# Performance work log

Measured on AMD Instinct MI355X. Metric: run time of the kernel, lower is better.

## Reference

```python
import jax, jax.numpy as jnp
from jax import lax
import numpy as np

D_MODEL = 1024
BATCH = 16
SEQ = 4096
DEPTH = 2
DEC_BATCH = 16
DEC_SEQ = 16
PAST_LEN = 2048

CHUNK = 64
A_WIDTH = 256
A_GROUPS = 4
A_GDIM = A_WIDTH // A_GROUPS
A_CHUNK = 128
B_HEADS = 4
B_DK = 64
B_DV = 64
B_KWIDTH = B_HEADS * B_DK
B_WIDTH = B_HEADS * B_DV
C_HEADS = 8
C_KV_HEADS = 2
C_REP = C_HEADS // C_KV_HEADS
C_HEAD_DIM = 64
C_WIDTH = C_HEADS * C_HEAD_DIM
C_KV_WIDTH = C_KV_HEADS * C_HEAD_DIM
WINDOW = 128
WIN_CHUNKS = WINDOW // CHUNK
CACHE_ROWS = min(WINDOW, PAST_LEN)
ROPE_DIM = C_HEAD_DIM // 4
ROPE_THETA = 500000.0
MIX_WIDTH = A_WIDTH + B_WIDTH + C_WIDTH
IN_SIZES = (A_WIDTH, A_WIDTH, A_WIDTH, B_KWIDTH, B_KWIDTH, B_WIDTH, B_WIDTH, C_WIDTH, C_KV_WIDTH, C_KV_WIDTH, C_WIDTH)
IN_WIDTH = sum(IN_SIZES)
DEEPNORM_ALPHA = (2 * DEPTH) ** 0.25
DEEPNORM_BETA = (8 * DEPTH) ** -0.25
LN_EPS = 1e-5
RMS_EPS = 1e-6


def layer_norm(x, g, b):
    xf = x.astype(jnp.float32)
    mu = xf.mean(-1, keepdims=True)
    var = jnp.square(xf - mu).mean(-1, keepdims=True)
    return ((xf - mu) * lax.rsqrt(var + LN_EPS) * g.astype(jnp.float32) + b.astype(jnp.float32)).astype(x.dtype)


def rope_partial(x, pos):
    half = ROPE_DIM // 2
    inv = jnp.power(jnp.float32(ROPE_THETA), -jnp.arange(0, ROPE_DIM, 2, dtype=jnp.float32) / ROPE_DIM)
    ang = pos.astype(jnp.float32)[:, None] * inv[None, :]
    cos = jnp.cos(ang)[None, :, None, :]
    sin = jnp.sin(ang)[None, :, None, :]
    xr = x[..., :ROPE_DIM].astype(jnp.float32)
    x1, x2 = xr[..., :half], xr[..., half:]
    rot = jnp.concatenate([x1 * cos - x2 * sin, x2 * cos + x1 * sin], axis=-1)
    return jnp.concatenate([rot.astype(x.dtype), x[..., ROPE_DIM:]], axis=-1)


def sgu(u, v, ln_g, ln_b, w_s, b_s):
    B_, T, _ = v.shape
    vn = layer_norm(v, ln_g, ln_b)
    L = min(T, A_CHUNK)
    nc = T // L
    vg = vn.reshape(B_, nc, L, A_GROUPS, A_GDIM)
    idx = jnp.arange(L)
    mask = (idx[None, :] // CHUNK) <= (idx[:, None] // CHUNK)
    ws = jnp.where(mask[None], w_s[:, :L, :L], jnp.zeros((), w_s.dtype))
    mixed = jnp.einsum('gij,bcjgd->bcigd', ws, vg) + b_s[:, :L].T[None, None, :, :, None]
    return u * mixed.reshape(B_, T, A_WIDTH).astype(u.dtype), vn


def hgrn2_block(q, k, v, logf, S):
    L = q.shape[1]
    G = jnp.cumsum(logf, axis=1)
    causal = jnp.tril(jnp.ones((L, L), dtype=bool))
    diff = G[:, :, None] - G[:, None, :]
    decay = jnp.exp(jnp.where(causal[None, :, :, None, None], diff, -jnp.inf))
    A = jnp.einsum('bihk,bjhk,bijhk->bhij', q, k, decay)
    o = jnp.einsum('bhij,bjhv->bihv', A, v) + jnp.einsum('bihk,bhkv->bihv', q * jnp.exp(G), S)
    GL = G[:, -1]
    S_new = jnp.exp(GL)[..., None] * S + jnp.einsum('bjhk,bjhv->bhkv', k * jnp.exp(GL[:, None] - G), v)
    return o, S_new


def hgrn2_scan(q, k, v, logf):
    B_, T, H, _ = q.shape
    nc = T // CHUNK

    def to_chunks(a):
        return a.reshape(B_, nc, CHUNK, H, a.shape[-1]).swapaxes(0, 1)

    def step(S, blk):
        qc, kc, vc, gc = blk
        o, S = hgrn2_block(qc, kc, vc, gc, S)
        return S, o

    S0 = jnp.zeros((B_, H, B_DK, B_DV), jnp.float32)
    S_T, o = lax.scan(step, S0, (to_chunks(q), to_chunks(k), to_chunks(v), to_chunks(logf)))
    return o.swapaxes(0, 1).reshape(B_, T, H, B_DV), S_T


def sink_attention(q, k, v, sinks, key_valid):
    B_, C, Q, H, D = q.shape
    qg = q.reshape(B_, C, Q, C_KV_HEADS, C_REP, D).astype(jnp.float32)
    s = jnp.einsum('bcqgrd,bckgd->bcgrqk', qg, k.astype(jnp.float32)) * (D ** -0.5)
    if key_valid is not None:
        s = jnp.where(key_valid[None, :, None, None, None, :], s, -jnp.inf)
    sink = jnp.broadcast_to(sinks.astype(jnp.float32).reshape(1, 1, C_KV_HEADS, C_REP, 1, 1), s.shape[:-1] + (1,))
    p = jax.nn.softmax(jnp.concatenate([s, sink], axis=-1), axis=-1)[..., :-1]
    o = jnp.einsum('bcgrqk,bckgd->bcqgrd', p, v.astype(jnp.float32))
    return o.reshape(B_, C, Q, H * D)


def swa_prompt(q, k, v, sinks):
    B_, T, H, D = q.shape
    nc = T // CHUNK
    pad = WIN_CHUNKS * CHUNK
    kp = jnp.pad(k, ((0, 0), (pad, 0), (0, 0), (0, 0)))
    vp = jnp.pad(v, ((0, 0), (pad, 0), (0, 0), (0, 0)))

    def band(a):
        return jnp.concatenate([a[:, w * CHUNK: w * CHUNK + T].reshape(B_, nc, CHUNK, C_KV_HEADS, D)
                                for w in range(WIN_CHUNKS + 1)], axis=2)

    valid = (jnp.arange(nc)[:, None] + jnp.arange(WIN_CHUNKS + 1)[None, :]) >= WIN_CHUNKS
    valid = jnp.repeat(valid, CHUNK, axis=1)
    o = sink_attention(q.reshape(B_, nc, CHUNK, H, D), band(kp), band(vp), sinks, valid)
    return o.reshape(B_, T, H * D)


def trunk_layer(x, pos, w_in, ln_v_g, ln_v_b, w_s, b_s, lb, norm_b_g, sinks, w_out, ln_g, ln_b,
                state=None, cache=None):
    B_, T, _ = x.shape
    h = x @ w_in
    split_pts = np.cumsum(IN_SIZES)[:-1].tolist()
    uA, vA, zA, qB, fB, iB, zB, qC, kC, vC, zC = jnp.split(h, split_pts, axis=-1)

    yA, vA_rows = sgu(uA, vA, ln_v_g, ln_v_b, w_s, b_s)
    yA = yA * jax.nn.silu(zA)

    f = lb + (1.0 - lb) * jax.nn.sigmoid(fB.astype(jnp.float32))
    logf = jnp.log(f).reshape(B_, T, B_HEADS, B_DK)
    kh = (1.0 - f).reshape(B_, T, B_HEADS, B_DK)
    qh = jax.nn.silu(qB.astype(jnp.float32)).reshape(B_, T, B_HEADS, B_DK)
    vh = iB.astype(jnp.float32).reshape(B_, T, B_HEADS, B_DV)
    if state is None:
        oB, S_new = hgrn2_scan(qh, kh, vh, logf)
    else:
        oB, S_new = hgrn2_block(qh, kh, vh, logf, state.astype(jnp.float32))
    oB = oB * lax.rsqrt(jnp.mean(jnp.square(oB), axis=-1, keepdims=True) + RMS_EPS) * norm_b_g.astype(jnp.float32)
    yB = oB.reshape(B_, T, B_WIDTH).astype(x.dtype) * jax.nn.silu(zB)

    q = rope_partial(qC.reshape(B_, T, C_HEADS, C_HEAD_DIM), pos)
    k = rope_partial(kC.reshape(B_, T, C_KV_HEADS, C_HEAD_DIM), pos)
    v = vC.reshape(B_, T, C_KV_HEADS, C_HEAD_DIM)
    if cache is None:
        oC = swa_prompt(q, k, v, sinks)
        k_keep, v_keep = k[:, -CACHE_ROWS:], v[:, -CACHE_ROWS:]
    else:
        ck, cv = cache
        k_all = jnp.concatenate([ck.astype(k.dtype), k], axis=1)
        v_all = jnp.concatenate([cv.astype(v.dtype), v], axis=1)
        oC = sink_attention(q[:, None], k_all[:, None], v_all[:, None], sinks, None)[:, 0]
        k_keep, v_keep = k, v
    yC = oC.astype(x.dtype) * jax.nn.silu(zC)

    mix = jnp.concatenate([yA, yB, yC], axis=-1)
    out = layer_norm(DEEPNORM_ALPHA * x + mix @ w_out, ln_g, ln_b)
    return out, vA_rows, S_new.astype(x.dtype), k_keep, v_keep


def setup_inputs(seed: int = 0) -> dict:
    key = jax.random.key(seed)
    ks = jax.random.split(key, 16)
    nrm = jax.random.normal
    f32 = jnp.float32
    return {
        "x_prompt": nrm(ks[0], (BATCH, SEQ, D_MODEL), f32),
        "x_sample": nrm(ks[1], (DEC_BATCH, DEC_SEQ, D_MODEL), f32),
        "cache_k": nrm(ks[2], (DEPTH, DEC_BATCH, CACHE_ROWS, C_KV_HEADS, C_HEAD_DIM), f32),
        "cache_v": nrm(ks[3], (DEPTH, DEC_BATCH, CACHE_ROWS, C_KV_HEADS, C_HEAD_DIM), f32),
        "state_hgrn": 0.5 * nrm(ks[4], (DEPTH, DEC_BATCH, B_HEADS, B_DK, B_DV), f32),
        "w_in": nrm(ks[5], (DEPTH, D_MODEL, IN_WIDTH), f32) * D_MODEL ** -0.5,
        "ln_v_g": 1.0 + 0.02 * nrm(ks[6], (DEPTH, A_WIDTH), f32),
        "ln_v_b": 0.02 * nrm(ks[7], (DEPTH, A_WIDTH), f32),
        "w_s": nrm(ks[8], (DEPTH, A_GROUPS, A_CHUNK, A_CHUNK), f32) * A_CHUNK ** -0.5,
        "b_s": 1.0 + 0.02 * nrm(ks[9], (DEPTH, A_GROUPS, A_CHUNK), f32),
        "lb_param": 0.1 * nrm(ks[10], (DEPTH, B_KWIDTH), f32),
        "norm_b_g": 1.0 + 0.02 * nrm(ks[11], (DEPTH, B_DV), f32),
        "sinks": 0.5 * nrm(ks[12], (DEPTH, C_HEADS), f32),
        "w_out": nrm(ks[13], (DEPTH, MIX_WIDTH, D_MODEL), f32) * (MIX_WIDTH ** -0.5) * DEEPNORM_BETA,
        "ln_g": 1.0 + 0.02 * nrm(ks[14], (DEPTH, D_MODEL), f32),
        "ln_b": 0.02 * nrm(ks[15], (DEPTH, D_MODEL), f32),
    }


def reference(x_prompt, x_sample, cache_k, cache_v, state_hgrn, w_in, ln_v_g, ln_v_b, w_s, b_s,
              lb_param, norm_b_g, sinks, w_out, ln_g, ln_b):
    lb_soft = jax.nn.softmax(lb_param.astype(jnp.float32), axis=0)
    lbs = jnp.cumsum(lb_soft, axis=0) - lb_soft[0]
    pos_p = jnp.arange(x_prompt.shape[1], dtype=jnp.int32)
    pos_s = PAST_LEN + jnp.arange(x_sample.shape[1], dtype=jnp.int32)
    yp, ys = x_prompt, x_sample
    kp_l, vp_l, Sp_l, ks_l, vs_l, Ss_l, va_l = [], [], [], [], [], [], []
    for l in range(DEPTH):
        yp, _, Sp, kp, vp = trunk_layer(yp, pos_p, w_in[l], ln_v_g[l], ln_v_b[l], w_s[l], b_s[l], lbs[l],
                                        norm_b_g[l], sinks[l], w_out[l], ln_g[l], ln_b[l])
        ys, va, Ss, kk, vv = trunk_layer(ys, pos_s, w_in[l], ln_v_g[l], ln_v_b[l], w_s[l], b_s[l], lbs[l],
                                         norm_b_g[l], sinks[l], w_out[l], ln_g[l], ln_b[l],
                                         state=state_hgrn[l], cache=(cache_k[l], cache_v[l]))
        kp_l.append(kp); vp_l.append(vp); Sp_l.append(Sp)
        ks_l.append(kk); vs_l.append(vv); Ss_l.append(Ss); va_l.append(va)
    return (yp, ys, jnp.stack(kp_l), jnp.stack(vp_l), jnp.stack(Sp_l),
            jnp.stack(ks_l), jnp.stack(vs_l), jnp.stack(Ss_l), jnp.stack(va_l))
```

## Files before the change

### kernel.hip

```cpp
#include <hip/hip_runtime.h>
#include <hip/hip_cooperative_groups.h>
#ifndef REP_PRO
#define REP_PRO 1
#endif
#ifndef REP_G1
#define REP_G1 1
#endif
#ifndef REP_MIXA
#define REP_MIXA 1
#endif
#ifndef REP_SCAN
#define REP_SCAN 1
#endif
#ifndef REP_HOUT
#define REP_HOUT 1
#endif
#ifndef REP_G2
#define REP_G2 1
#endif
#ifndef REP_LN
#define REP_LN 1
#endif
#include <cstdio>
#include <cmath>
// ... 22 lines not shown
constexpr size_t WS_MIX = WS_H + (size_t)MTOT * INW * 2;
constexpr size_t WS_UT = WS_MIX + (size_t)MTOT * MIXW * 2;
constexpr size_t WS_SB = WS_UT + (size_t)NUNIT * 4 * 4096 * 4;
constexpr size_t WS_DEC = WS_SB + (size_t)NUNIT * 4 * 4096 * 2;
constexpr size_t WS_WSB = WS_DEC + (size_t)NUNIT * 4 * 64 * 4;
constexpr size_t WS_RT = WS_WSB + 2ull * 4 * 128 * 128 * 2;
constexpr size_t WS_KVS = WS_RT + 4112ull * 8 * 8;
constexpr size_t WS_LB = WS_KVS + 2ull * 16 * 144 * 256 * 2;
constexpr size_t WS_BAR = WS_LB + 2ull * 256 * 4;
constexpr size_t WS_END = WS_BAR + 16384;

constexpr size_t O_YP = 0;
constexpr size_t O_YS = O_YP + (size_t)NTOKP * DM;
constexpr size_t O_KP = O_YS + (size_t)NTOKS * DM;
constexpr size_t O_VP = O_KP + 2ull * 16 * 128 * 128;
constexpr size_t O_HP = O_VP + 2ull * 16 * 128 * 128;
constexpr size_t O_KS = O_HP + 2ull * 16 * 4 * 4096;
constexpr size_t O_VS = O_KS + 2ull * 16 * 16 * 128;
constexpr size_t O_HS = O_VS + 2ull * 16 * 16 * 128;
constexpr size_t O_SV = O_HS + 2ull * 16 * 4 * 4096;

struct Params {
    const float* x_prompt; const float* x_sample; const float* cache_k; const float* cache_v; const float* state_hgrn;
    const float* w_in; const float* ln_v_g; const float* ln_v_b; const float* w_s; const float* b_s; const float* lb_param;
    const float* norm_b_g; const float* sinks; const float* w_out; const float* ln_g; const float* ln_b;
    float* out; unsigned char* ws;
    float inv[8];
};

extern __shared__ __attribute__((aligned(16))) unsigned char shm[];

DI unsigned cvt_pk_bf16(float lo, float hi) { unsigned r; asm volatile("v_cvt_pk_bf16_f32 %0, %1, %2" : "=v"(r) : "v"(lo), "v"(hi)); return r; }
DI u16 f2bf(float x) { return (u16)(cvt_pk_bf16(x, 0.f) & 0xffffu); }
DI size_t hidx(size_t row, int col) { return (size_t)(col >> 8) * ((size_t)MTOT * 256) + row * 256 + (size_t)(col & 255); }
DI float bf2f(u16 v) { return __uint_as_float(((unsigned)v) << 16); }
DI unsigned f2h(float x) { return (unsigned)__builtin_bit_cast(u16, (_Float16)x); }
DI float h2f(u16 b) { return (float)__builtin_bit_cast(_Float16, b); }
DI float bflo(unsigned w) { return __uint_as_float(w << 16); }
DI float bfhi(unsigned w) { return __uint_as_float(w & 0xffff0000u); }
DI float silu_f(float x) { return x * __builtin_amdgcn_rcpf(1.f + __expf(-x)); }
DI float wave_sum(float v) {
#pragma unroll
    for (int o = 1; o < 64; o <<= 1) v += __shfl_xor(v, o);
    return v;
}
DI int tid_opaque() { int t = threadIdx.x; asm volatile("" : "+v"(t)); return t; }
DI s16x4 tr_read4(const u16* p) { return __builtin_amdgcn_ds_read_tr16_b64_v4i16((__attribute__((address_space(3))) s16x4*)p); }
#define MFMA16(a, b, c) __builtin_amdgcn_mfma_f32_16x16x32_bf16((a), (b), (c), 0, 0, 0)


#define XB_TMO      128
#define XB_XCNT(j)  (256  + 64 * (j))
#define XB_XSUB(j)  (1280 + 64 * (j))
#define XB_XGEN(j)  (2304 + 64 * (j))
#define XB_TOP      3328
#define XB_TOPGEN   3392
#define XCD_BAR_WORDS 3456
#define XB_SPIN_CAP (1u << 22)
#define LAS __attribute__((address_space(3)))
DI unsigned xb_ld(unsigned* p) { return __hip_atomic_load(p, __ATOMIC_RELAXED, __HIP_MEMORY_SCOPE_AGENT); }
DI unsigned xb_add(unsigned* p, unsigned v) { return __hip_atomic_fetch_add(p, v, __ATOMIC_RELAXED, __HIP_MEMORY_SCOPE_AGENT); }
DI unsigned xb_xcc_id() { return (unsigned)__builtin_amdgcn_s_getreg((3 << 11) | 20) & 0xFu; }
#define XB_SPIN(cond, bar) do { unsigned _sp = 0; while (cond) { __builtin_amdgcn_s_sleep(1); \
    if ((++_sp & 255u) == 0u) { if (xb_ld(&(bar)[XB_TMO])) break; if (_sp > XB_SPIN_CAP) { atomicAdd(&(bar)[XB_TMO], 1u); break; } } } } while (0)
struct XcdBarrier { unsigned* bar; unsigned x; volatile LAS unsigned* st; };
DI XcdBarrier xcd_barrier_post(unsigned* bar, volatile LAS unsigned* st) {
    XcdBarrier b; b.bar = bar; b.x = xb_xcc_id(); b.st = st;
// ... 145 lines not shown

struct EpiIn {
    unsigned char* ws; float* out; int l;
    DI void operator()(const f32x4 (&acc)[2][2][4][2], int brow, int bcol, int wr, int wc, int fr, int fq) const {
        int ll = l; asm volatile("" : "+s"(ll));
        u16* H = (u16*)(ws + WS_H); const float* RT = (const float*)(ws + WS_RT);
        float* okp = out + O_KP + (size_t)ll * 16 * 128 * 128; float* ovp = out + O_VP + (size_t)ll * 16 * 128 * 128;
        float* oks = out + O_KS + (size_t)ll * 16 * 16 * 128; float* ovs = out + O_VS + (size_t)ll * 16 * 16 * 128;
        u16* KVS = (u16*)(ws + WS_KVS) + (size_t)ll * 16 * 144 * 256;
        int type[2];
#pragma unroll
        for (int bj = 0; bj < 2; ++bj) {
            const int cb = bcol + bj * HALF; int ty;
            if (cb < C_ZA) ty = 0; else if (cb < C_FB) ty = 1; else if (cb < C_IB) ty = 5; else if (cb < C_ZB) ty = 0; else if (cb < C_QC) ty = 1;
            else if (cb < C_KC) ty = 2; else if (cb == C_KC) ty = 3; else if (cb == C_VC) ty = 4; else ty = 1;
            type[bj] = ty;
        }
        const int cin = wc * 32 + fq * 8;
        f32x4 lbv[2][2];
#pragma unroll
        for (int bj = 0; bj < 2; ++bj) {
            lbv[bj][0] = (f32x4){0.f, 0.f, 0.f, 0.f}; lbv[bj][1] = (f32x4){0.f, 0.f, 0.f, 0.f};
            if (type[bj] == 5) { const float* lbp = (const float*)(ws + WS_LB) + ll * 256 + (bcol + bj * HALF - C_FB) + cin; lbv[bj][0] = *(const f32x4*)lbp; lbv[bj][1] = *(const f32x4*)(lbp + 4); }
        }
#pragma unroll
        for (int ai = 0; ai < 2; ++ai)
#pragma unroll
            for (int m = 0; m < 4; ++m) {
                const int row = brow + ai * HALF + wr * 64 + m * 16 + fr;
                int posidx, kvo = -1; float* ko = nullptr; float* vo = nullptr; u16* kvs = nullptr;
                if (row < NTOKP) { const int b = row >> 12, t = row & 4095; posidx = t;
                    if (t >= SEQ - 128) { kvo = (b * 128 + (t - (SEQ - 128))) * 128; ko = okp; vo = ovp; } }
                else { const int s = row - NTOKP, sb = s >> 4, st = s & 15; posidx = 4096 + st; kvo = (sb * 16 + st) * 128; ko = oks; vo = ovs; kvs = KVS + (size_t)(sb * 144 + 128 + st) * 256; }
#pragma unroll
                for (int bj = 0; bj < 2; ++bj) {
                    const int cb = bcol + bj * HALF, ty = type[bj];
                    f32x4 v0 = acc[ai][bj][m][0], v1 = acc[ai][bj][m][1];
                    if (ty == 1) {
#pragma unroll
                        for (int j = 0; j < 4; ++j) { v0[j] = silu_f(v0[j]); v1[j] = silu_f(v1[j]); }
                    } else if (ty == 5) {
                        const f32x4 l0 = lbv[bj][0], l1 = lbv[bj][1];
#pragma unroll
                        for (int j = 0; j < 4; ++j) {
                            const float t0 = __expf(-v0[j]), t1 = __expf(-v1[j]);
                            const float s0 = __builtin_amdgcn_rcpf(1.f + t0), s1 = __builtin_amdgcn_rcpf(1.f + t1);
                            const float k0 = (1.f - l0[j]) * t0 * s0, k1 = (1.f - l1[j]) * t1 * s1;
                            const float f0 = l0[j] + (1.f - l0[j]) * s0, f1 = l1[j] + (1.f - l1[j]) * s1;
                            v0[j] = (k0 <= 0.5f) ? k0 : -f0; v1[j] = (k1 <= 0.5f) ? k1 : -f1;
                        }
                    } else if (ty == 2 || ty == 3) {
                        if ((wc & 1) == 0) {
                            const f32x4 c0 = *(const f32x4*)(RT + (size_t)posidx * 16), c1 = *(const f32x4*)(RT + (size_t)posidx * 16 + 4), c2 = *(const f32x4*)(RT + (size_t)posidx * 16 + 8), c3 = *(const f32x4*)(RT + (size_t)posidx * 16 + 12);
                            const float cs[8] = {c0[0], c0[2], c1[0], c1[2], c2[0], c2[2], c3[0], c3[2]}, sn[8] = {c0[1], c0[3], c1[1], c1[3], c2[1], c2[3], c3[1], c3[3]};
#pragma unroll
                            for (int e = 0; e < 8; ++e) {
                                const float mine = (e < 4) ? v0[e & 3] : v1[e & 3];
                                const float pv = __shfl_xor(mine, 16);
                                const float rot = (fq == 0) ? (mine * cs[e] - pv * sn[e]) : (mine * cs[e] + pv * sn[e]);
                                const float res = (fq < 2) ? rot : mine;
                                if (e < 4) v0[e & 3] = res; else v1[e & 3] = res;
                            }
                        }
                        if (ty == 3) { if (kvo >= 0) { *(f32x4*)(ko + kvo + cin) = v0; *(f32x4*)(ko + kvo + cin + 4) = v1; } }
                        else { v0 = v0 * 0.18033688011112042f; v1 = v1 * 0.18033688011112042f; }
                    } else if (ty == 4) { if (kvo >= 0) { *(f32x4*)(vo + kvo + cin) = v0; *(f32x4*)(vo + kvo + cin + 4) = v1; } }
                    u32x4 w; w.x = cvt_pk_bf16(v0[0], v0[1]); w.y = cvt_pk_bf16(v0[2], v0[3]); w.z = cvt_pk_bf16(v1[0], v1[1]); w.w = cvt_pk_bf16(v1[2], v1[3]);
                    if (ty == 5) {
                        w.x = f2h(v0[0]) | (f2h(v0[1]) << 16); w.y = f2h(v0[2]) | (f2h(v0[3]) << 16); w.z = f2h(v1[0]) | (f2h(v1[1]) << 16); w.w = f2h(v1[2]) | (f2h(v1[3]) << 16);
                    }
                    __builtin_nontemporal_store(w, (u32x4*)(H + hidx((size_t)row, cb + cin)));
                    if ((ty == 3 || ty == 4) && kvs) *(u32x4*)(kvs + (cb + cin - C_KC)) = w;
                }
                asm volatile("" ::: "memory");
            }
    }
};
struct EpiOut {
    unsigned char* ws;
    DI void operator()(const f32x4 (&acc)[2][2][4][2], int brow, int bcol, int wr, int wc, int fr, int fq) const {
        size_t zo = WS_H; asm volatile("" : "+s"(zo));
        u16* Z = (u16*)(ws + zo); const u16* XB = (const u16*)(ws + zo - WS_H + WS_XB);
        u32x4 xw[2][4][2];
#pragma unroll
        for (int ai = 0; ai < 2; ++ai)
#pragma unroll
            for (int m = 0; m < 4; ++m)
#pragma unroll
                for (int bj = 0; bj < 2; ++bj)
                    xw[ai][m][bj] = *(const u32x4*)(XB + (size_t)(brow + ai * HALF + wr * 64 + m * 16 + fr) * DM + bcol + bj * HALF + wc * 32 + fq * 8);
#pragma unroll
        for (int ai = 0; ai < 2; ++ai)
#pragma unroll
            for (int m = 0; m < 4; ++m) {
                const int row = brow + ai * HALF + wr * 64 + m * 16 + fr;
#pragma unroll
                for (int bj = 0; bj < 2; ++bj) {
                    const int col0 = bcol + bj * HALF + wc * 32 + fq * 8;
                    const u32x4 x4 = xw[ai][m][bj];
                    f32x4 v0 = acc[ai][bj][m][0], v1 = acc[ai][bj][m][1];
                    v0[0] += ALPHA * bflo(x4.x); v0[1] += ALPHA * bfhi(x4.x); v0[2] += ALPHA * bflo(x4.y); v0[3] += ALPHA * bfhi(x4.y);
                    v1[0] += ALPHA * bflo(x4.z); v1[1] += ALPHA * bfhi(x4.z); v1[2] += ALPHA * bflo(x4.w); v1[3] += ALPHA * bfhi(x4.w);
                    u32x4 w; w.x = cvt_pk_bf16(v0[0], v0[1]); w.y = cvt_pk_bf16(v0[2], v0[3]); w.z = cvt_pk_bf16(v1[0], v1[1]); w.w = cvt_pk_bf16(v1[2], v1[3]);
                    __builtin_nontemporal_store(w, (u32x4*)(Z + (size_t)row * DM + col0));
// ... 168 lines not shown
#pragma unroll
            for (int dt = 0; dt < 4; ++dt) {
                const u16* vr = Vl + (32 * s2 + 4 * fq + (fr >> 2)) * VROW + dt * 16 + 4 * (fr & 3);
                const s16x4 lo = tr_read4(vr), hi = tr_read4(vr + 16 * VROW);
                const bf16x8 a = __builtin_shufflevector(lo, hi, 0, 1, 2, 3, 4, 5, 6, 7);
                o[dt][0] = MFMA16(a, pb[0][s2], o[dt][0]); o[dt][1] = MFMA16(a, pb[1][s2], o[dt][1]);
            }
        }
#pragma unroll
        for (int qt = 0; qt < 2; ++qt) {
            const int q = q0 + qt * 16 + fr;
            if (q < nq) {
#pragma unroll
                for (int dt = 0; dt < 4; ++dt) {
                    const int d = dt * 16 + fq * 4;
                    const u32x2 z2 = zw[qt][dt];
                    const f32x4 ov = o[dt][qt] * inv_den[qt];
                    u32x2 w; w.x = cvt_pk_bf16(ov[0] * bflo(z2.x), ov[1] * bfhi(z2.x)); w.y = cvt_pk_bf16(ov[2] * bflo(z2.y), ov[3] * bfhi(z2.y));
                    *(u32x2*)(Out + (size_t)q * ostride + r * 64 + d) = w;
                }
            }
        }
    }
    __syncthreads();
}

DI void attn_run(const Params& p, int l, int run) {
    unsigned char* ws = p.ws;
    const u16* H = (const u16*)(ws + WS_H); u16* MIX = (u16*)(ws + WS_MIX);
    u16* Kl = (u16*)shm; u16* Vl = Kl + 4 * 64 * VROW;
    const int tid = tid_opaque(), wid = __builtin_amdgcn_readfirstlane(tid >> 6), lane = tid & 63, fr = lane & 15, fq = lane >> 4;
    const int r = wid >> 1, q0 = (wid & 1) * 32;
    const int b = run >> 4, g = (run >> 3) & 1, c0 = (run & 7) * 8;
    const size_t rb = (size_t)b * SEQ;
    u16* Mb = MIX + (size_t)b * SEQ * MIXW;
    const int lkey = tid >> 3, ld0 = (tid & 7) * 8;
    const float sink = p.sinks[l * 8 + g * 4 + r] * 1.4426950408889634f;
    {
        u32x4 kv3[3], vv3[3];
#pragma unroll
        for (int i = 0; i < 3; ++i) {
            const int ch = c0 - 2 + i;
            kv3[i] = (u32x4){0u, 0u, 0u, 0u}; vv3[i] = (u32x4){0u, 0u, 0u, 0u};
            if (ch >= 0) { const size_t rr = rb + ch * 64 + lkey; kv3[i] = *(const u32x4*)(H + hidx(rr, C_KC + g * 64 + ld0)); vv3[i] = *(const u32x4*)(H + hidx(rr, C_VC + g * 64 + ld0)); }
        }
#pragma unroll
        for (int i = 0; i < 3; ++i) {
            const int ch = c0 - 2 + i;
            if (ch >= 0) { *(u32x4*)(Kl + ((ch & 3) * 64 + lkey) * VROW + ld0) = kv3[i]; *(u32x4*)(Vl + ((ch & 3) * 64 + lkey) * VROW + ld0) = vv3[i]; }
        }
    }
    bf16x8 bq[2][2];
#pragma unroll
    for (int qt = 0; qt < 2; ++qt)
#pragma unroll
        for (int ks = 0; ks < 2; ++ks) bq[qt][ks] = *(const bf16x8*)(H + hidx(rb + c0 * 64 + q0 + qt * 16 + fr, C_QC + g * 256 + r * 64 + ks * 32 + fq * 8));
    __syncthreads();
#pragma unroll 1
    for (int u = 0; u < 8; ++u) {
        const int c = c0 + u;
        const int nch = min(c + 1, 3), cf = c - nch + 1, nkt = nch * 4;
        u32x4 kn = {0u, 0u, 0u, 0u}, vn = {0u, 0u, 0u, 0u}; bf16x8 bqn[2][2];
        if (u < 7) {
            const size_t rr = rb + (c + 1) * 64 + lkey;
            kn = *(const u32x4*)(H + hidx(rr, C_KC + g * 64 + ld0)); vn = *(const u32x4*)(H + hidx(rr, C_VC + g * 64 + ld0));
#pragma unroll
            for (int qt = 0; qt < 2; ++qt)
#pragma unroll
                for (int ks = 0; ks < 2; ++ks) bqn[qt][ks] = *(const bf16x8*)(H + hidx(rb + (c + 1) * 64 + q0 + qt * 16 + fr, C_QC + g * 256 + r * 64 + ks * 32 + fq * 8));
        } else {
#pragma unroll
            for (int qt = 0; qt < 2; ++qt)
#pragma unroll
                for (int ks = 0; ks < 2; ++ks) bqn[qt][ks] = bq[qt][ks];
        }
        u32x2 zw[2][4];
#pragma unroll
        for (int qt = 0; qt < 2; ++qt)
#pragma unroll
            for (int dt = 0; dt < 4; ++dt) zw[qt][dt] = *(const u32x2*)(H + hidx(rb + c * 64 + q0 + qt * 16 + fr, C_ZC + g * 256 + r * 64 + dt * 16 + fq * 4));
        f32x4 st[12][2];
#pragma unroll
        for (int kt = 0; kt < 12; ++kt) {
            st[kt][0] = (f32x4){0.f, 0.f, 0.f, 0.f}; st[kt][1] = (f32x4){0.f, 0.f, 0.f, 0.f};
            if (kt < nkt) {
                const int row = (((cf + (kt >> 2)) & 3) * 64 + (kt & 3) * 16 + fr);
                const bf16x8 a0 = *(const bf16x8*)(Kl + row * VROW + fq * 8), a1 = *(const bf16x8*)(Kl + row * VROW + 32 + fq * 8);
#pragma unroll
                for (int qt = 0; qt < 2; ++qt) { st[kt][qt] = MFMA16(a0, bq[qt][0], st[kt][qt]); st[kt][qt] = MFMA16(a1, bq[qt][1], st[kt][qt]); }
            }
        }
        float inv_den[2];
        bf16x8 pb[2][6];
#pragma unroll
        for (int qt = 0; qt < 2; ++qt) {
            float mx = sink;
#pragma unroll
            for (int kt = 0; kt < 12; ++kt) if (kt < nkt) {
#pragma unroll
                for (int j = 0; j < 4; ++j) mx = fmaxf(mx, st[kt][qt][j]);
            }
            mx = fmaxf(mx, __shfl_xor(mx, 16)); mx = fmaxf(mx, __shfl_xor(mx, 32));
            float sum = 0.f;
#pragma unroll
            for (int kt = 0; kt < 12; ++kt) {
                if (kt < nkt) {
#pragma unroll
                    for (int j = 0; j < 4; ++j) { const float e = __builtin_amdgcn_exp2f(st[kt][qt][j] - mx); st[kt][qt][j] = e; sum += e; }
                }
            }
            sum += __shfl_xor(sum, 16); sum += __shfl_xor(sum, 32);
            inv_den[qt] = 1.f / (sum + __builtin_amdgcn_exp2f(sink - mx));
#pragma unroll
// ... 23 lines not shown
            u16* orow = Mb + (size_t)(c * 64 + q0 + qt * 16 + fr) * MIXW + 512 + g * 256 + r * 64;
#pragma unroll
            for (int dt = 0; dt < 4; ++dt) {
                const u32x2 z2 = zw[qt][dt];
                const f32x4 ov = o[dt][qt] * inv_den[qt];
                u32x2 w; w.x = cvt_pk_bf16(ov[0] * bflo(z2.x), ov[1] * bfhi(z2.x)); w.y = cvt_pk_bf16(ov[2] * bflo(z2.y), ov[3] * bfhi(z2.y));
                *(u32x2*)(orow + dt * 16 + fq * 4) = w;
            }
        }
        if (u < 7) {
            *(u32x4*)(Kl + (((c + 1) & 3) * 64 + lkey) * VROW + ld0) = kn; *(u32x4*)(Vl + (((c + 1) & 3) * 64 + lkey) * VROW + ld0) = vn;
        }
#pragma unroll
        for (int qt = 0; qt < 2; ++qt)
#pragma unroll
            for (int ks = 0; ks < 2; ++ks) bq[qt][ks] = bqn[qt][ks];
        __syncthreads();
    }
}

constexpr int VS2 = 272;
DI void sgu_prompt_unit(const Params& p, int l, int unit) {
    unsigned char* ws = p.ws;
    const u16* H = (const u16*)(ws + WS_H); u16* MIX = (u16*)(ws + WS_MIX);
    const u16* WSB = (const u16*)(ws + WS_WSB) + (size_t)l * 4 * 128 * 128;
    u16* vn = (u16*)shm;
    const int tid = tid_opaque(), wid = __builtin_amdgcn_readfirstlane(tid >> 6), lane = tid & 63, fr = lane & 15, fq = lane >> 4;
    const int T0 = unit * 128;
    const int g = wid >> 1, ih = wid & 1;
    const int nks = ih ? 4 : 2;
    const int tok = wid * 16 + (lane >> 2), part = lane & 3;
    u32x4 vraw[8];
#pragma unroll
    for (int j = 0; j < 8; ++j) vraw[j] = *(const u32x4*)(H + hidx((size_t)(T0 + tok), C_VA + j * 32 + part * 8));
    bf16x8 wf[4][4];
#pragma unroll
    for (int ks = 0; ks < 4; ++ks) if (ks < nks) {
#pragma unroll
        for (int mm = 0; mm < 4; ++mm) wf[ks][mm] = *(const bf16x8*)(WSB + ((size_t)g * 128 + (ih * 4 + mm) * 16 + fr) * 128 + ks * 32 + fq * 8);
    }
    {
        float s = 0.f, s2 = 0.f;
#pragma unroll
        for (int j = 0; j < 8; ++j) {
            const u32x4 w = vraw[j];
            const float x0 = bflo(w.x), x1 = bfhi(w.x), x2 = bflo(w.y), x3 = bfhi(w.y), x4 = bflo(w.z), x5 = bfhi(w.z), x6 = bflo(w.w), x7 = bfhi(w.w);
            s += ((x0 + x1) + (x2 + x3)) + ((x4 + x5) + (x6 + x7));
            s2 += ((x0 * x0 + x1 * x1) + (x2 * x2 + x3 * x3)) + ((x4 * x4 + x5 * x5) + (x6 * x6 + x7 * x7));
        }
        s += __shfl_xor(s, 1); s += __shfl_xor(s, 2); s2 += __shfl_xor(s2, 1); s2 += __shfl_xor(s2, 2);
        const float mu = s * (1.f / 256.f);
        const float var = fmaxf(s2 * (1.f / 256.f) - mu * mu, 0.f);
        const float rs = rsqrtf(var + 1e-5f);
#pragma unroll
        for (int j = 0; j < 8; ++j) {
            const int ch = j * 32 + part * 8;
            const f32x4 g0 = *(const f32x4*)(p.ln_v_g + l * 256 + ch), g1 = *(const f32x4*)(p.ln_v_g + l * 256 + ch + 4);
            const f32x4 b0 = *(const f32x4*)(p.ln_v_b + l * 256 + ch), b1 = *(const f32x4*)(p.ln_v_b + l * 256 + ch + 4);
            const u32x4 w = vraw[j];
            u32x4 o;
            o.x = cvt_pk_bf16((bflo(w.x) - mu) * rs * g0[0] + b0[0], (bfhi(w.x) - mu) * rs * g0[1] + b0[1]);
            o.y = cvt_pk_bf16((bflo(w.y) - mu) * rs * g0[2] + b0[2], (bfhi(w.y) - mu) * rs * g0[3] + b0[3]);
            o.z = cvt_pk_bf16((bflo(w.z) - mu) * rs * g1[0] + b1[0], (bfhi(w.z) - mu) * rs * g1[1] + b1[1]);
            o.w = cvt_pk_bf16((bflo(w.w) - mu) * rs * g1[2] + b1[2], (bfhi(w.w) - mu) * rs * g1[3] + b1[3]);
            *(u32x4*)(vn + tok * VS2 + ch) = o;
        }
    }
    __syncthreads();
    {
        u32x2 uw[4][4], zw[4][4];
#pragma unroll
        for (int mm = 0; mm < 4; ++mm) {
            const size_t rowH = (size_t)(T0 + (ih * 4 + mm) * 16 + fr);
#pragma unroll
            for (int n = 0; n < 4; ++n) { const int ch = g * 64 + n * 16 + fq * 4; uw[mm][n] = *(const u32x2*)(H + hidx(rowH, C_UA + ch)); zw[mm][n] = *(const u32x2*)(H + hidx(rowH, C_ZA + ch)); }
        }
        f32x4 acc[4][4];
#pragma unroll
        for (int mm = 0; mm < 4; ++mm)
#pragma unroll
            for (int n = 0; n < 4; ++n) acc[mm][n] = (f32x4){0.f, 0.f, 0.f, 0.f};
#pragma unroll
        for (int ks = 0; ks < 4; ++ks) if (ks < nks) {
            bf16x8 af[4];
#pragma unroll
            for (int n = 0; n < 4; ++n) {
                const u16* vr = vn + (ks * 32 + fq * 8 + (fr >> 2)) * VS2 + g * 64 + n * 16 + 4 * (fr & 3);
                const s16x4 lo = tr_read4(vr), hi = tr_read4(vr + 4 * VS2);
                af[n] = __builtin_shufflevector(lo, hi, 0, 1, 2, 3, 4, 5, 6, 7);
            }
#pragma unroll
            for (int mm = 0; mm < 4; ++mm)
#pragma unroll
                for (int n = 0; n < 4; ++n) acc[mm][n] = MFMA16(af[n], wf[ks][mm], acc[mm][n]);
        }
#pragma unroll
        for (int mm = 0; mm < 4; ++mm) {
            const int i = (ih * 4 + mm) * 16 + fr;
            const float bias = p.b_s[(l * 4 + g) * 128 + i];
            const size_t rowM = (size_t)(T0 + i) * MIXW;
#pragma unroll
            for (int n = 0; n < 4; ++n) {
                const int ch = g * 64 + n * 16 + fq * 4;
                const u32x2 u2 = uw[mm][n], z2 = zw[mm][n];
                const f32x4 a = acc[mm][n];
                u32x2 w;
                w.x = cvt_pk_bf16((a[0] + bias) * bflo(u2.x) * bflo(z2.x), (a[1] + bias) * bfhi(u2.x) * bfhi(z2.x));
                w.y = cvt_pk_bf16((a[2] + bias) * bflo(u2.y) * bflo(z2.y), (a[3] + bias) * bfhi(u2.y) * bfhi(z2.y));
                *(u32x2*)(MIX + rowM + ch) = w;
            }
        }
    }
    __syncthreads();
}

DI void sgu_sample_unit(const Params& p, int l, int b) {
    unsigned char* ws = p.ws;
    const u16* H = (const u16*)(ws + WS_H); u16* MIX = (u16*)(ws + WS_MIX);
    float* vn = (float*)shm;
    const int tid = tid_opaque(), wid = __builtin_amdgcn_readfirstlane(tid >> 6), lane = tid & 63;
    const int T0 = NTOKP + b * 16;
    const f32x4 g = *(const f32x4*)(p.ln_v_g + l * 256 + lane * 4), bb = *(const f32x4*)(p.ln_v_b + l * 256 + lane * 4);
    for (int tt = 0; tt < 2; ++tt) {
        const int tok = wid * 2 + tt;
        const u32x2 w = *(const u32x2*)(H + hidx((size_t)(T0 + tok), C_VA + lane * 4));
        float x0 = bflo(w.x), x1 = bfhi(w.x), x2 = bflo(w.y), x3 = bfhi(w.y);
        const float mu = wave_sum((x0 + x1) + (x2 + x3)) * (1.f / 256.f);
        x0 -= mu; x1 -= mu; x2 -= mu; x3 -= mu;
        const float var = wave_sum((x0 * x0 + x1 * x1) + (x2 * x2 + x3 * x3)) * (1.f / 256.f);
        const float rs = rsqrtf(var + 1e-5f);
        f32x4 o; o[0] = x0 * rs * g[0] + bb[0]; o[1] = x1 * rs * g[1] + bb[1]; o[2] = x2 * rs * g[2] + bb[2]; o[3] = x3 * rs * g[3] + bb[3];
        *(f32x4*)(vn + tok * 256 + lane * 4) = o;
        *(f32x4*)(p.out + O_SV + ((size_t)(l * 16 + b) * 16 + tok) * 256 + lane * 4) = o;
    }
    __syncthreads();
    for (int e = 0; e < 8; ++e) {
        const int o = tid + 512 * e, i = o >> 8, ch = o & 255, g4 = ch >> 6;
        const float* wrow = p.w_s + ((size_t)(l * 4 + g4) * 128 + i) * 128;
        float s = p.b_s[(l * 4 + g4) * 128 + i];
        for (int j = 0; j < 16; ++j) s += wrow[j] * vn[j * 256 + ch];
        const size_t rowH = (size_t)(T0 + i);
        MIX[(size_t)(T0 + i) * MIXW + ch] = f2bf(s * bf2f(H[hidx(rowH, C_UA + ch)]) * bf2f(H[hidx(rowH, C_ZA + ch)]));
    }
    __syncthreads();
}

constexpr int HS = 72;
struct HgIn { u32x4 fb[4], q[4], v[4]; };
template <bool NEEDQ>
DI void hg_load(HgIn& x, const u16* __restrict__ H, int u, int hh, int half, int lane) {
    const int T0 = (u < NCH) ? u * 64 : NTOKP + (u - NCH) * 16, len = (u < NCH) ? 64 : 16;
#pragma unroll
    for (int i = 0; i < 4; ++i) {
        const int idx = half * 64 + lane + i * 128, j = idx >> 3, c8 = idx & 7;
        x.fb[i] = (u32x4){0u, 0u, 0u, 0u}; x.v[i] = (u32x4){0u, 0u, 0u, 0u}; x.q[i] = (u32x4){0u, 0u, 0u, 0u};
        if (j < len) {
            const size_t rr = (size_t)(T0 + j); const int cc = hh * 64 + c8 * 8;
            x.fb[i] = *(const u32x4*)(H + hidx(rr, C_FB + cc)); x.v[i] = *(const u32x4*)(H + hidx(rr, C_IB + cc));
            if (NEEDQ) x.q[i] = *(const u32x4*)(H + hidx(rr, C_QB + cc));
        }
    }
}
DI void hgrn_local_body(const Params& p, int l, int u, const HgIn& x) {
    unsigned char* ws = p.ws;
    u16* UT = (u16*)(ws + WS_UT); float* DEC = (float*)(ws + WS_DEC);
    const float* LB = (const float*)(ws + WS_LB) + l * 256;
    const int tid = tid_opaque(), wid = __builtin_amdgcn_readfirstlane(tid >> 6), lane = tid & 63, fr = lane & 15, fq = lane >> 4;
    const int hh = wid >> 1, half = wid & 1;
    const int len = (u < NCH) ? 64 : 16;
    u16* vN = (u16*)shm + hh * (3 * 64 * HS);
    u16* kT = vN + 64 * HS;
    u16* fN = kT + 64 * HS;
    float* tot = (float*)(shm + 4 * 3 * 64 * HS * 2);
#pragma unroll
    for (int i = 0; i < 4; ++i) { const int idx = half * 64 + lane + i * 128, j = idx >> 3, c8 = idx & 7; *(u32x4*)(vN + j * HS + c8 * 8) = x.v[i]; *(u32x4*)(fN + j * HS + c8 * 8) = x.fb[i]; }
    __syncthreads();
    const float lb = LB[hh * 64 + lane];
    float fg[32], kk[32];
    float own = 1.f;
#pragma unroll
    for (int jj = 0; jj < 32; ++jj) {
        const int j = half * 32 + jj;
        const float gv = h2f(fN[j * HS + lane]);
        const float kv = (gv >= 0.f) ? gv : 1.f + gv, fv = (gv >= 0.f) ? 1.f - gv : -gv;
        fg[jj] = fv; kk[jj] = kv; own *= fv;
    }
    tot[(hh * 2 + half) * 64 + lane] = own;
    __syncthreads();
    {
        const float other = tot[(hh * 2 + (1 - half)) * 64 + lane];
        float s = half ? 1.f : other;
        unsigned pk[16];
// ... 98 lines not shown
}

DI void hgrn_out_body(const Params& p, int l, int u, const HgIn& x) {
    unsigned char* ws = p.ws;
    const u16* H = (const u16*)(ws + WS_H); u16* MIX = (u16*)(ws + WS_MIX);
    const u16* SBUF = (const u16*)(ws + WS_SB);
    const float* LB = (const float*)(ws + WS_LB) + l * 256;
    const int tid = tid_opaque(), wid = __builtin_amdgcn_readfirstlane(tid >> 6), lane = tid & 63, fr = lane & 15, fq = lane >> 4;
    const int hh = wid >> 1, half = wid & 1;
    const int T0 = (u < NCH) ? u * 64 : NTOKP + (u - NCH) * 16, len = (u < NCH) ? 64 : 16;
    u16* vN = (u16*)shm + hh * (4 * 64 * HS);
    u16* kh = vN + 64 * HS;
    u16* qh = kh + 64 * HS;
    u16* qt = qh + 64 * HS;
    float* tot = (float*)(shm + 4 * 4 * 64 * HS * 2);
#pragma unroll
    for (int i = 0; i < 4; ++i) {
        const int idx = half * 64 + lane + i * 128, j = idx >> 3, c8 = idx & 7;
        *(u32x4*)(vN + j * HS + c8 * 8) = x.v[i]; *(u32x4*)(kh + j * HS + c8 * 8) = x.fb[i]; *(u32x4*)(qh + j * HS + c8 * 8) = x.q[i];
    }
    bf16x8 sfr[2][4];
    {
        const u16* Sg = SBUF + ((size_t)u * 4 + hh) * 4096;
#pragma unroll
        for (int ks = 0; ks < 2; ++ks)
#pragma unroll
            for (int vt = 0; vt < 4; ++vt) sfr[ks][vt] = *(const bf16x8*)(Sg + (vt * 16 + fr) * 64 + ks * 32 + fq * 8);
    }
    u32x2 zw[2][4];
#pragma unroll
    for (int ii = 0; ii < 2; ++ii) {
        const int i = min((half * 2 + ii) * 16 + fr, len - 1);
#pragma unroll
        for (int vt = 0; vt < 4; ++vt) zw[ii][vt] = *(const u32x2*)(H + hidx((size_t)(T0 + i), C_ZB + hh * 64 + vt * 16 + fq * 4));
    }
    __syncthreads();
    const float lb = LB[hh * 64 + lane];
    float fg[32], kk[32];
    float own = 1.f;
#pragma unroll
    for (int jj = 0; jj < 32; ++jj) {
        const int j = half * 32 + jj;
        const float gv = h2f(kh[j * HS + lane]);
        const float kv = (gv >= 0.f) ? gv : 1.f + gv, fv = (gv >= 0.f) ? 1.f - gv : -gv;
        own *= fv; fg[jj] = fv; kk[jj] = kv;
    }
    tot[(hh * 2 + half) * 64 + lane] = own;
    float qhv[32];
    if (half) {
        float D = 1.f;
#pragma unroll
        for (int jj = 0; jj < 32; ++jj) {
            const int j = 32 + jj;
            D *= fg[jj];
            const float qv = bf2f(qh[j * HS + lane]) * D;
            qhv[jj] = qv;
            kh[j * HS + lane] = f2bf(kk[jj] * __builtin_amdgcn_rcpf(D));
            qh[j * HS + lane] = f2bf(qv);
        }
    } else {
        float R = 1.f;
#pragma unroll
        for (int jj = 31; jj >= 0; --jj) {
            const int j = jj;
            const float qv = bf2f(qh[j * HS + lane]) * __builtin_amdgcn_rcpf(R);
            qhv[jj] = qv;
            kh[j * HS + lane] = f2bf(kk[jj] * R);
// ... 152 lines not shown
        }
    }
}

DI void phase_mix_a(const Params& p, int l) {
    unsigned char* ws = p.ws;
    const u16* H = (const u16*)(ws + WS_H); u16* MIX = (u16*)(ws + WS_MIX);
    constexpr int N_AT = 256, N_HL = NCH, N_SG = 512;
    const int G = gridDim.x;
    int w = blockIdx.x;
    for (; w < N_AT; w += G) attn_run(p, l, w);
    asm volatile("" ::: "memory");
    for (; w < N_AT + N_HL / 4; w += G) hgrn_local_run(p, l, (w - N_AT) * 4, 4);
    asm volatile("" ::: "memory");
    for (; w < N_AT + N_HL / 4 + N_SG; w += G) sgu_prompt_unit(p, l, w - N_AT - N_HL / 4);
}

DI void phase_mix_b(const Params& p, int l) {
    unsigned char* ws = p.ws;
    const u16* H = (const u16*)(ws + WS_H); u16* MIX = (u16*)(ws + WS_MIX);
    const u16* KVS = (const u16*)(ws + WS_KVS) + (size_t)l * 16 * 144 * 256;
    constexpr int N_HO = NCH / 4 + 16, N_HL = 16, N_AS = 32, N_SS = 16;
    const int G = gridDim.x;
    int w = blockIdx.x;
    for (; w < N_HO; w += G) { if (w < NCH / 4) hgrn_out_run(p, l, w * 4, 4); else hgrn_out_run(p, l, NCH + (w - NCH / 4), 1); }
    asm volatile("" ::: "memory");
    for (; w < N_HO + N_HL; w += G) hgrn_local_run(p, l, NCH + (w - N_HO), 1);
    asm volatile("" ::: "memory");
    for (; w < N_HO + N_HL + N_AS; w += G) {
        const int r = w - (N_HO + N_HL);
        const int g = r & 1, b = r >> 1;
        const size_t Tq = (size_t)NTOKP + b * 16;
        const u16* kv = KVS + (size_t)b * 144 * 256;
        attn_unit(H + hidx(Tq, C_QC + g * 256), 256, 16, kv + g * 64, kv + 128 + g * 64, 256, 144,
                  H + hidx(Tq, C_ZC + g * 256), 256, MIX + Tq * MIXW + 512 + g * 256, MIXW, p.sinks + l * 8 + g * 4);
    }
    asm volatile("" ::: "memory");
    for (; w < N_HO + N_HL + N_AS + N_SS; w += G) sgu_sample_unit(p, l, w - (N_HO + N_HL + N_AS));
}

__global__ void __launch_bounds__(512, 2) fwd_megakernel(Params p) {
    cg::grid_group grid = cg::this_grid();
    unsigned char* ws = p.ws;
    volatile LAS unsigned* st = (volatile LAS unsigned*)((LAS unsigned char*)shm + (LDS_BYTES - 16));
    if (threadIdx.x == 0) { st[0] = 0u; st[1] = 0u; }
    __syncthreads();
    XcdBarrier xb = xcd_barrier_post((unsigned*)(ws + WS_BAR), st);
    for (int rep = 0; rep < REP_PRO; ++rep) { phase_prologue(p); if (rep + 1 < REP_PRO) xcd_barrier(xb); }
    grid.sync();
    const int G = gridDim.x, wg = blockIdx.x;
#pragma unroll 1
    for (int l = 0; l < 2; ++l) {
#pragma unroll 1
        for (int rep = 0; rep < REP_G1; ++rep) {
            EpiIn e; e.ws = ws; e.out = p.out; e.l = l;
            #ifndef G1_WGM
#define G1_WGM 8
#endif
            StaticOrder so; so.init(NTOKP / BM, INW / BM, G, wg, 0, G1_WGM);
            gemm_phase((const u16*)(ws + WS_XB), (const u16*)(ws + WS_WTIN) + (size_t)l * INW * DM, so, e);
            xcd_barrier(xb);
        }
#pragma unroll 1
        for (int rep = 0; rep < REP_MIXA; ++rep) { phase_mix_a(p, l); xcd_barrier(xb); }
#pragma unroll 1
        for (int rep = 0; rep < REP_SCAN; ++rep) {
            if (wg < 12) {
                EpiIn e; e.ws = ws; e.out = p.out; e.l = l;
// ... 53 lines not shown
```

Measured before the change: 1.856 ms.

## Store input-projection buffer H row-major instead of 256-column panels

```diff
diff --git a/kernel.hip b/kernel.hip
--- a/kernel.hip
+++ b/kernel.hip
@@ -78,7 +78,6 @@
 
 DI unsigned cvt_pk_bf16(float lo, float hi) { unsigned r; asm volatile("v_cvt_pk_bf16_f32 %0, %1, %2" : "=v"(r) : "v"(lo), "v"(hi)); return r; }
 DI u16 f2bf(float x) { return (u16)(cvt_pk_bf16(x, 0.f) & 0xffffu); }
-DI size_t hidx(size_t row, int col) { return (size_t)(col >> 8) * ((size_t)MTOT * 256) + row * 256 + (size_t)(col & 255); }
 DI float bf2f(u16 v) { return __uint_as_float(((unsigned)v) << 16); }
 DI unsigned f2h(float x) { return (unsigned)__builtin_bit_cast(u16, (_Float16)x); }
 DI float h2f(u16 b) { return (float)__builtin_bit_cast(_Float16, b); }
@@ -290,6 +289,7 @@
                 if (row < NTOKP) { const int b = row >> 12, t = row & 4095; posidx = t;
                     if (t >= SEQ - 128) { kvo = (b * 128 + (t - (SEQ - 128))) * 128; ko = okp; vo = ovp; } }
                 else { const int s = row - NTOKP, sb = s >> 4, st = s & 15; posidx = 4096 + st; kvo = (sb * 16 + st) * 128; ko = oks; vo = ovs; kvs = KVS + (size_t)(sb * 144 + 128 + st) * 256; }
+                u16* hrow = H + (size_t)row * INW;
 #pragma unroll
                 for (int bj = 0; bj < 2; ++bj) {
                     const int cb = bcol + bj * HALF, ty = type[bj];
@@ -327,7 +327,7 @@
                     if (ty == 5) {
                         w.x = f2h(v0[0]) | (f2h(v0[1]) << 16); w.y = f2h(v0[2]) | (f2h(v0[3]) << 16); w.z = f2h(v1[0]) | (f2h(v1[1]) << 16); w.w = f2h(v1[2]) | (f2h(v1[3]) << 16);
                     }
-                    __builtin_nontemporal_store(w, (u32x4*)(H + hidx((size_t)row, cb + cin)));
+                    __builtin_nontemporal_store(w, (u32x4*)(hrow + cb + cin));
                     if ((ty == 3 || ty == 4) && kvs) *(u32x4*)(kvs + (cb + cin - C_KC)) = w;
                 }
                 asm volatile("" ::: "memory");
@@ -562,7 +562,7 @@
     const int tid = tid_opaque(), wid = __builtin_amdgcn_readfirstlane(tid >> 6), lane = tid & 63, fr = lane & 15, fq = lane >> 4;
     const int r = wid >> 1, q0 = (wid & 1) * 32;
     const int b = run >> 4, g = (run >> 3) & 1, c0 = (run & 7) * 8;
-    const size_t rb = (size_t)b * SEQ;
+    const u16* Hb = H + (size_t)b * SEQ * INW;
     u16* Mb = MIX + (size_t)b * SEQ * MIXW;
     const int lkey = tid >> 3, ld0 = (tid & 7) * 8;
     const float sink = p.sinks[l * 8 + g * 4 + r] * 1.4426950408889634f;
@@ -572,7 +572,7 @@
         for (int i = 0; i < 3; ++i) {
             const int ch = c0 - 2 + i;
             kv3[i] = (u32x4){0u, 0u, 0u, 0u}; vv3[i] = (u32x4){0u, 0u, 0u, 0u};
-            if (ch >= 0) { const size_t rr = rb + ch * 64 + lkey; kv3[i] = *(const u32x4*)(H + hidx(rr, C_KC + g * 64 + ld0)); vv3[i] = *(const u32x4*)(H + hidx(rr, C_VC + g * 64 + ld0)); }
+            if (ch >= 0) { const u16* srow = Hb + (size_t)(ch * 64 + lkey) * INW; kv3[i] = *(const u32x4*)(srow + C_KC + g * 64 + ld0); vv3[i] = *(const u32x4*)(srow + C_VC + g * 64 + ld0); }
         }
 #pragma unroll
         for (int i = 0; i < 3; ++i) {
@@ -584,7 +584,7 @@
 #pragma unroll
     for (int qt = 0; qt < 2; ++qt)
 #pragma unroll
-        for (int ks = 0; ks < 2; ++ks) bq[qt][ks] = *(const bf16x8*)(H + hidx(rb + c0 * 64 + q0 + qt * 16 + fr, C_QC + g * 256 + r * 64 + ks * 32 + fq * 8));
+        for (int ks = 0; ks < 2; ++ks) bq[qt][ks] = *(const bf16x8*)(Hb + (size_t)(c0 * 64 + q0 + qt * 16 + fr) * INW + C_QC + g * 256 + r * 64 + ks * 32 + fq * 8);
     __syncthreads();
 #pragma unroll 1
     for (int u = 0; u < 8; ++u) {
@@ -592,12 +592,12 @@
         const int nch = min(c + 1, 3), cf = c - nch + 1, nkt = nch * 4;
         u32x4 kn = {0u, 0u, 0u, 0u}, vn = {0u, 0u, 0u, 0u}; bf16x8 bqn[2][2];
         if (u < 7) {
-            const size_t rr = rb + (c + 1) * 64 + lkey;
-            kn = *(const u32x4*)(H + hidx(rr, C_KC + g * 64 + ld0)); vn = *(const u32x4*)(H + hidx(rr, C_VC + g * 64 + ld0));
+            const u16* srow = Hb + (size_t)((c + 1) * 64 + lkey) * INW;
+            kn = *(const u32x4*)(srow + C_KC + g * 64 + ld0); vn = *(const u32x4*)(srow + C_VC + g * 64 + ld0);
 #pragma unroll
             for (int qt = 0; qt < 2; ++qt)
 #pragma unroll
-                for (int ks = 0; ks < 2; ++ks) bqn[qt][ks] = *(const bf16x8*)(H + hidx(rb + (c + 1) * 64 + q0 + qt * 16 + fr, C_QC + g * 256 + r * 64 + ks * 32 + fq * 8));
+                for (int ks = 0; ks < 2; ++ks) bqn[qt][ks] = *(const bf16x8*)(Hb + (size_t)((c + 1) * 64 + q0 + qt * 16 + fr) * INW + C_QC + g * 256 + r * 64 + ks * 32 + fq * 8);
         } else {
 #pragma unroll
             for (int qt = 0; qt < 2; ++qt)
@@ -608,7 +608,7 @@
 #pragma unroll
         for (int qt = 0; qt < 2; ++qt)
 #pragma unroll
-            for (int dt = 0; dt < 4; ++dt) zw[qt][dt] = *(const u32x2*)(H + hidx(rb + c * 64 + q0 + qt * 16 + fr, C_ZC + g * 256 + r * 64 + dt * 16 + fq * 4));
+            for (int dt = 0; dt < 4; ++dt) zw[qt][dt] = *(const u32x2*)(Hb + (size_t)(c * 64 + q0 + qt * 16 + fr) * INW + C_ZC + g * 256 + r * 64 + dt * 16 + fq * 4);
         f32x4 st[12][2];
 #pragma unroll
         for (int kt = 0; kt < 12; ++kt) {
@@ -698,7 +698,7 @@
     const int tok = wid * 16 + (lane >> 2), part = lane & 3;
     u32x4 vraw[8];
 #pragma unroll
-    for (int j = 0; j < 8; ++j) vraw[j] = *(const u32x4*)(H + hidx((size_t)(T0 + tok), C_VA + j * 32 + part * 8));
+    for (int j = 0; j < 8; ++j) vraw[j] = *(const u32x4*)(H + (size_t)(T0 + tok) * INW + C_VA + j * 32 + part * 8);
     bf16x8 wf[4][4];
 #pragma unroll
     for (int ks = 0; ks < 4; ++ks) if (ks < nks) {
@@ -734,12 +734,12 @@
     }
     __syncthreads();
     {
-        u32x2 uw[4][4], zw[4][4];
+        u32x4 uw[4][2], zw[4][2];
 #pragma unroll
         for (int mm = 0; mm < 4; ++mm) {
-            const size_t rowH = (size_t)(T0 + (ih * 4 + mm) * 16 + fr);
-#pragma unroll
-            for (int n = 0; n < 4; ++n) { const int ch = g * 64 + n * 16 + fq * 4; uw[mm][n] = *(const u32x2*)(H + hidx(rowH, C_UA + ch)); zw[mm][n] = *(const u32x2*)(H + hidx(rowH, C_ZA + ch)); }
+            const size_t rowH = (size_t)(T0 + (ih * 4 + mm) * 16 + fr) * INW;
+#pragma unroll
+            for (int nn = 0; nn < 2; ++nn) { const int ch = g * 64 + nn * 32 + fq * 8; uw[mm][nn] = *(const u32x4*)(H + rowH + C_UA + ch); zw[mm][nn] = *(const u32x4*)(H + rowH + C_ZA + ch); }
         }
         f32x4 acc[4][4];
 #pragma unroll
@@ -751,7 +751,7 @@
             bf16x8 af[4];
 #pragma unroll
             for (int n = 0; n < 4; ++n) {
-                const u16* vr = vn + (ks * 32 + fq * 8 + (fr >> 2)) * VS2 + g * 64 + n * 16 + 4 * (fr & 3);
+                const u16* vr = vn + (ks * 32 + fq * 8 + (fr >> 2)) * VS2 + g * 64 + (n >> 1) * 32 + 8 * (fr & 3) + 4 * (n & 1);
                 const s16x4 lo = tr_read4(vr), hi = tr_read4(vr + 4 * VS2);
                 af[n] = __builtin_shufflevector(lo, hi, 0, 1, 2, 3, 4, 5, 6, 7);
             }
@@ -766,14 +766,16 @@
             const float bias = p.b_s[(l * 4 + g) * 128 + i];
             const size_t rowM = (size_t)(T0 + i) * MIXW;
 #pragma unroll
-            for (int n = 0; n < 4; ++n) {
-                const int ch = g * 64 + n * 16 + fq * 4;
-                const u32x2 u2 = uw[mm][n], z2 = zw[mm][n];
-                const f32x4 a = acc[mm][n];
-                u32x2 w;
-                w.x = cvt_pk_bf16((a[0] + bias) * bflo(u2.x) * bflo(z2.x), (a[1] + bias) * bfhi(u2.x) * bfhi(z2.x));
-                w.y = cvt_pk_bf16((a[2] + bias) * bflo(u2.y) * bflo(z2.y), (a[3] + bias) * bfhi(u2.y) * bfhi(z2.y));
-                *(u32x2*)(MIX + rowM + ch) = w;
+            for (int nn = 0; nn < 2; ++nn) {
+                const int ch = g * 64 + nn * 32 + fq * 8;
+                const u32x4 u4 = uw[mm][nn], z4 = zw[mm][nn];
+                const f32x4 a = acc[mm][2 * nn], b2 = acc[mm][2 * nn + 1];
+                u32x4 w;
+                w.x = cvt_pk_bf16((a[0] + bias) * bflo(u4.x) * bflo(z4.x), (a[1] + bias) * bfhi(u4.x) * bfhi(z4.x));
+                w.y = cvt_pk_bf16((a[2] + bias) * bflo(u4.y) * bflo(z4.y), (a[3] + bias) * bfhi(u4.y) * bfhi(z4.y));
+                w.z = cvt_pk_bf16((b2[0] + bias) * bflo(u4.z) * bflo(z4.z), (b2[1] + bias) * bfhi(u4.z) * bfhi(z4.z));
+                w.w = cvt_pk_bf16((b2[2] + bias) * bflo(u4.w) * bflo(z4.w), (b2[3] + bias) * bfhi(u4.w) * bfhi(z4.w));
+                *(u32x4*)(MIX + rowM + ch) = w;
             }
         }
     }
@@ -789,7 +791,7 @@
     const f32x4 g = *(const f32x4*)(p.ln_v_g + l * 256 + lane * 4), bb = *(const f32x4*)(p.ln_v_b + l * 256 + lane * 4);
     for (int tt = 0; tt < 2; ++tt) {
         const int tok = wid * 2 + tt;
-        const u32x2 w = *(const u32x2*)(H + hidx((size_t)(T0 + tok), C_VA + lane * 4));
+        const u32x2 w = *(const u32x2*)(H + (size_t)(T0 + tok) * INW + C_VA + lane * 4);
         float x0 = bflo(w.x), x1 = bfhi(w.x), x2 = bflo(w.y), x3 = bfhi(w.y);
         const float mu = wave_sum((x0 + x1) + (x2 + x3)) * (1.f / 256.f);
         x0 -= mu; x1 -= mu; x2 -= mu; x3 -= mu;
@@ -805,8 +807,8 @@
         const float* wrow = p.w_s + ((size_t)(l * 4 + g4) * 128 + i) * 128;
         float s = p.b_s[(l * 4 + g4) * 128 + i];
         for (int j = 0; j < 16; ++j) s += wrow[j] * vn[j * 256 + ch];
-        const size_t rowH = (size_t)(T0 + i);
-        MIX[(size_t)(T0 + i) * MIXW + ch] = f2bf(s * bf2f(H[hidx(rowH, C_UA + ch)]) * bf2f(H[hidx(rowH, C_ZA + ch)]));
+        const size_t rowH = (size_t)(T0 + i) * INW;
+        MIX[(size_t)(T0 + i) * MIXW + ch] = f2bf(s * bf2f(H[rowH + C_UA + ch]) * bf2f(H[rowH + C_ZA + ch]));
     }
     __syncthreads();
 }
@@ -821,9 +823,9 @@
         const int idx = half * 64 + lane + i * 128, j = idx >> 3, c8 = idx & 7;
         x.fb[i] = (u32x4){0u, 0u, 0u, 0u}; x.v[i] = (u32x4){0u, 0u, 0u, 0u}; x.q[i] = (u32x4){0u, 0u, 0u, 0u};
         if (j < len) {
-            const size_t rr = (size_t)(T0 + j); const int cc = hh * 64 + c8 * 8;
-            x.fb[i] = *(const u32x4*)(H + hidx(rr, C_FB + cc)); x.v[i] = *(const u32x4*)(H + hidx(rr, C_IB + cc));
-            if (NEEDQ) x.q[i] = *(const u32x4*)(H + hidx(rr, C_QB + cc));
+            const u16* row = H + (size_t)(T0 + j) * INW + hh * 64 + c8 * 8;
+            x.fb[i] = *(const u32x4*)(row + C_FB); x.v[i] = *(const u32x4*)(row + C_IB);
+            if (NEEDQ) x.q[i] = *(const u32x4*)(row + C_QB);
         }
     }
 }
@@ -988,7 +990,7 @@
     for (int ii = 0; ii < 2; ++ii) {
         const int i = min((half * 2 + ii) * 16 + fr, len - 1);
 #pragma unroll
-        for (int vt = 0; vt < 4; ++vt) zw[ii][vt] = *(const u32x2*)(H + hidx((size_t)(T0 + i), C_ZB + hh * 64 + vt * 16 + fq * 4));
+        for (int vt = 0; vt < 4; ++vt) zw[ii][vt] = *(const u32x2*)(H + (size_t)(T0 + i) * INW + C_ZB + hh * 64 + vt * 16 + fq * 4);
     }
     __syncthreads();
     const float lb = LB[hh * 64 + lane];
@@ -1207,8 +1209,8 @@
         const int g = r & 1, b = r >> 1;
         const size_t Tq = (size_t)NTOKP + b * 16;
         const u16* kv = KVS + (size_t)b * 144 * 256;
-        attn_unit(H + hidx(Tq, C_QC + g * 256), 256, 16, kv + g * 64, kv + 128 + g * 64, 256, 144,
-                  H + hidx(Tq, C_ZC + g * 256), 256, MIX + Tq * MIXW + 512 + g * 256, MIXW, p.sinks + l * 8 + g * 4);
+        attn_unit(H + Tq * INW + C_QC + g * 256, INW, 16, kv + g * 64, kv + 128 + g * 64, 256, 144,
+                  H + Tq * INW + C_ZC + g * 256, INW, MIX + Tq * MIXW + 512 + g * 256, MIXW, p.sinks + l * 8 + g * 4);
     }
     asm volatile("" ::: "memory");
     for (; w < N_HO + N_HL + N_AS + N_SS; w += G) sgu_sample_unit(p, l, w - (N_HO + N_HL + N_AS));
```

Result: no change. 1.839 ms (-0.9%).
